# Kernel optimization log

Hardware: AMD Instinct MI355X
Metric: run time of the kernel (lower is better)

## Reference

```python
"""Hybrid bidirectional encoder block (Hymba-style parallel head groups).

Each layer: sandwich RMSNorm around (a) a token-mixing sub-layer whose single
combined input projection is partitioned between a bidirectional RWKV-7 time
mixer (16 heads x 64) and a Conformer convolution module (1024 channels),
whose outputs are concatenated into one output projection, and (b) a dense
squared-ReLU MLP (4*D_MODEL).

Inputs : x_prompt (BATCH, SEQ, D_MODEL), x_sample (DEC_BATCH, DEC_SEQ, D_MODEL),
         per-layer weights stacked on a leading DEPTH axis.
Outputs: (y_prompt (BATCH, SEQ, D_MODEL), y_sample (DEC_BATCH, DEC_SEQ, D_MODEL)).
"""
import jax, jax.numpy as jnp
from jax import lax

D_MODEL = 2048
BATCH = 2
SEQ = 8192
DEPTH = 1
DEC_BATCH = 1
DEC_SEQ = 8192

D_RWKV = D_MODEL // 2
D_CONV = D_MODEL - D_RWKV
HEAD_DIM = 64
N_HEADS = D_RWKV // HEAD_DIM
DECAY_LORA = 64
AAA_LORA = 64
GATE_LORA = 160
CONV_WIDTH = 31
CONV_HALF = CONV_WIDTH // 2
D_FF = 4 * D_MODEL
RMS_EPS = 1e-6
LN_EPS = 1e-5
GN_EPS = 64e-5
L2_EPS = 1e-12
RWKV_COLS = 3 * D_RWKV + 2 * DECAY_LORA + 2 * AAA_LORA + GATE_LORA
IN_COLS = RWKV_COLS + 2 * D_CONV


def _rms(x, g):
    xf = x.astype(jnp.float32)
    y = xf * lax.rsqrt(jnp.mean(xf * xf, axis=-1, keepdims=True) + RMS_EPS)
    return (y * g.astype(jnp.float32)).astype(x.dtype)


def _centred_shift(z, mu_prev, mu_next):
    zp = jnp.pad(z, ((0, 0), (1, 0), (0, 0)))[:, :-1]
    zn = jnp.pad(z, ((0, 0), (0, 1), (0, 0)))[:, 1:]
    return z + mu_prev * (zp - z) + mu_next * (zn - z)


def _wkv_scan(r, w, k, v, kk, a, reverse):
    B, T, H, N = r.shape

    def step(S, inp):
        r_t, w_t, k_t, v_t, kk_t, a_t = inp
        sa = jnp.einsum('bhvk,bhk->bhv', S, kk_t)
        S = (S * w_t[:, :, None, :]
             - jnp.einsum('bhv,bhk->bhvk', sa, kk_t * a_t)
             + jnp.einsum('bhv,bhk->bhvk', v_t, k_t))
        y = jnp.einsum('bhvk,bhk->bhv', S, r_t)
        return S, y

    xs = tuple(jnp.swapaxes(t, 0, 1) for t in (r, w, k, v, kk, a))
    S0 = jnp.zeros((B, H, N, N), jnp.float32)
    _, y = lax.scan(step, S0, xs, reverse=reverse)
    return jnp.swapaxes(y, 0, 1)


def _heads(t):
    B, T, _ = t.shape
    return t.reshape(B, T, N_HEADS, HEAD_DIM)


def _rwkv_direction(r, k, v, kk, xw, xa, w0, w2, a0, a2, k_a, reverse):
    w_log = -jax.nn.softplus(-(w0 + jnp.tanh(xw) @ w2)) - 0.5
    w = jnp.exp(-jnp.exp(w_log))
    a = jax.nn.sigmoid(a0 + xa @ a2)
    k_mod = k * (1.0 + (a - 1.0) * k_a)
    return _wkv_scan(_heads(r), _heads(w), _heads(k_mod), _heads(v), kk, _heads(a), reverse)


def _layer(x, g_pre_mix, w_in, mu_prev, mu_next, w0_f, w2_f, w0_b, w2_b,
           a0_f, a2_f, a0_b, a2_b, g2, k_k, k_a, r_k, gn_w, gn_b,
           dw_w, dw_b, cln_w, cln_b, w_out, g_post_mix, g_pre_mlp,
           w_up, w_down, g_post_mlp):
    B, T, _ = x.shape
    h = _rms(x, g_pre_mix)
    z = h @ w_in
    z_rwkv = _centred_shift(z[..., :RWKV_COLS], mu_prev, mu_next).astype(jnp.float32)
    z_conv = z[..., RWKV_COLS:]

    o = 0
    r = z_rwkv[..., o:o + D_RWKV]; o += D_RWKV
    k = z_rwkv[..., o:o + D_RWKV]; o += D_RWKV
    v = z_rwkv[..., o:o + D_RWKV]; o += D_RWKV
    xw_f = z_rwkv[..., o:o + DECAY_LORA]; o += DECAY_LORA
    xw_b = z_rwkv[..., o:o + DECAY_LORA]; o += DECAY_LORA
    xa_f = z_rwkv[..., o:o + AAA_LORA]; o += AAA_LORA
    xa_b = z_rwkv[..., o:o + AAA_LORA]; o += AAA_LORA
    xg = z_rwkv[..., o:o + GATE_LORA]

    f32 = lambda t: t.astype(jnp.float32)
    g = jax.nn.sigmoid(xg) @ f32(g2)
    kk = _heads(k * f32(k_k))
    kk = kk / jnp.maximum(jnp.sqrt(jnp.sum(kk * kk, axis=-1, keepdims=True)), L2_EPS)

    y_f = _rwkv_direction(r, k, v, kk, xw_f, xa_f, f32(w0_f), f32(w2_f), f32(a0_f), f32(a2_f), f32(k_a), False)
    y_b = _rwkv_direction(r, k, v, kk, xw_b, xa_b, f32(w0_b), f32(w2_b), f32(a0_b), f32(a2_b), f32(k_a), True)
    y = y_f + y_b

    mu = jnp.mean(y, axis=-1, keepdims=True)
    var = jnp.mean(jnp.square(y - mu), axis=-1, keepdims=True)
    y = ((y - mu) * lax.rsqrt(var + GN_EPS)).reshape(B, T, D_RWKV) * f32(gn_w) + f32(gn_b)
    rh, kh, vh = _heads(r), _heads(k), _heads(v)
    bonus = (jnp.sum(rh * kh * f32(r_k), axis=-1, keepdims=True) * vh).reshape(B, T, D_RWKV)
    o_rwkv = ((y + bonus) * g).astype(x.dtype)

    u = z_conv[..., :D_CONV] * jax.nn.sigmoid(z_conv[..., D_CONV:])
    c = lax.conv_general_dilated(u, dw_w[:, None, :], window_strides=(1,),
                                 padding=((CONV_HALF, CONV_HALF),),
                                 dimension_numbers=('NWC', 'WIO', 'NWC'),
                                 feature_group_count=D_CONV) + dw_b
    cf = c.astype(jnp.float32)
    cm = jnp.mean(cf, axis=-1, keepdims=True)
    cv = jnp.mean(jnp.square(cf - cm), axis=-1, keepdims=True)
    cf = (cf - cm) * lax.rsqrt(cv + LN_EPS) * f32(cln_w) + f32(cln_b)
    o_conv = jax.nn.silu(cf).astype(x.dtype)

    mix = jnp.concatenate([o_rwkv, o_conv], axis=-1) @ w_out
    x = x + _rms(mix, g_post_mix)

    hm = _rms(x, g_pre_mlp)
    ff = jnp.square(jax.nn.relu(hm @ w_up)) @ w_down
    return x + _rms(ff, g_post_mlp)


def _trunk(x, weights):
    for l in range(DEPTH):
        x = _layer(x, *[p[l] for p in weights])
    return x


def setup_inputs(seed: int = 0) -> dict:
    key = jax.random.key(seed)
    ks = jax.random.split(key, 32)
    nrm = lambda k, shape, s: jax.random.normal(k, shape, jnp.float32) * s
    L = DEPTH
    return {
        "x_prompt": nrm(ks[0], (BATCH, SEQ, D_MODEL), 1.0),
        "x_sample": nrm(ks[1], (DEC_BATCH, DEC_SEQ, D_MODEL), 1.0),
        "g_pre_mix": 1.0 + nrm(ks[2], (L, D_MODEL), 0.02),
        "w_in": nrm(ks[3], (L, D_MODEL, IN_COLS), D_MODEL ** -0.5),
        "mu_prev": jax.random.uniform(ks[4], (L, RWKV_COLS), jnp.float32, 0.0, 0.5),
        "mu_next": jax.random.uniform(ks[5], (L, RWKV_COLS), jnp.float32, 0.0, 0.5),
        "w0_f": jax.random.uniform(ks[6], (L, D_RWKV), jnp.float32, -1.5, 0.5),
        "w2_f": nrm(ks[7], (L, DECAY_LORA, D_RWKV), 0.1 * DECAY_LORA ** -0.5),
        "w0_b": jax.random.uniform(ks[8], (L, D_RWKV), jnp.float32, -1.5, 0.5),
        "w2_b": nrm(ks[9], (L, DECAY_LORA, D_RWKV), 0.1 * DECAY_LORA ** -0.5),
        "a0_f": nrm(ks[10], (L, D_RWKV), 0.1),
        "a2_f": nrm(ks[11], (L, AAA_LORA, D_RWKV), 0.1 * AAA_LORA ** -0.5),
        "a0_b": nrm(ks[12], (L, D_RWKV), 0.1),
        "a2_b": nrm(ks[13], (L, AAA_LORA, D_RWKV), 0.1 * AAA_LORA ** -0.5),
        "g2": nrm(ks[14], (L, GATE_LORA, D_RWKV), GATE_LORA ** -0.5),
        "k_k": 0.85 + nrm(ks[15], (L, D_RWKV), 0.02),
        "k_a": 1.0 + nrm(ks[16], (L, D_RWKV), 0.02),
        "r_k": nrm(ks[17], (L, N_HEADS, HEAD_DIM), 0.1),
        "gn_w": 1.0 + nrm(ks[18], (L, D_RWKV), 0.02),
        "gn_b": nrm(ks[19], (L, D_RWKV), 0.01),
        "dw_w": nrm(ks[20], (L, CONV_WIDTH, D_CONV), CONV_WIDTH ** -0.5),
        "dw_b": nrm(ks[21], (L, D_CONV), 0.01),
        "cln_w": 1.0 + nrm(ks[22], (L, D_CONV), 0.02),
        "cln_b": nrm(ks[23], (L, D_CONV), 0.01),
        "w_out": nrm(ks[24], (L, D_MODEL, D_MODEL), D_MODEL ** -0.5),
        "g_post_mix": 1.0 + nrm(ks[25], (L, D_MODEL), 0.02),
        "g_pre_mlp": 1.0 + nrm(ks[26], (L, D_MODEL), 0.02),
        "w_up": nrm(ks[27], (L, D_MODEL, D_FF), D_MODEL ** -0.5),
        "w_down": nrm(ks[28], (L, D_FF, D_MODEL), D_FF ** -0.5),
        "g_post_mlp": 1.0 + nrm(ks[29], (L, D_MODEL), 0.02),
    }


def reference(x_prompt, x_sample, g_pre_mix, w_in, mu_prev, mu_next, w0_f, w2_f,
              w0_b, w2_b, a0_f, a2_f, a0_b, a2_b, g2, k_k, k_a, r_k, gn_w, gn_b,
              dw_w, dw_b, cln_w, cln_b, w_out, g_post_mix, g_pre_mlp, w_up,
              w_down, g_post_mlp):
    weights = (g_pre_mix, w_in, mu_prev, mu_next, w0_f, w2_f, w0_b, w2_b,
               a0_f, a2_f, a0_b, a2_b, g2, k_k, k_a, r_k, gn_w, gn_b,
               dw_w, dw_b, cln_w, cln_b, w_out, g_post_mix, g_pre_mlp,
               w_up, w_down, g_post_mlp)
    y_prompt = _trunk(x_prompt, weights)
    y_sample = _trunk(x_sample, weights)
    return (y_prompt, y_sample)
```

## Files before the change

### kernel.hip

```cpp
#include <hip/hip_runtime.h>
#include <hip/hip_cooperative_groups.h>
#include <cstdio>
#include <cstdint>
namespace cg = cooperative_groups;
namespace pg8 {
#define PG8_LAS __attribute__((address_space(3)))
typedef unsigned short bf16_t;
typedef short bf16x8 __attribute__((ext_vector_type(8)));
typedef float f32x4 __attribute__((ext_vector_type(4)));
typedef unsigned u32x4 __attribute__((ext_vector_type(4)));
constexpr int BM = 256, BK = 64, HALF = 128, HTB = HALF * BK * 2  , STAGE_BYTES = 8 * HTB, NXCD = 8, WGM = 8;

__host__ __device__ __forceinline__ int lds_byte(int r, int c) { const int st = (r >> 4) * 2 + (c >> 5), rr = r & 15, cc = c & 31, ob = rr * 64 + cc * 2; return st * 1024 + (ob ^ (((ob >> 9) & 1) << 5)); }
__host__ __device__ __forceinline__ void stage_rc(int b, int& R, int& C) { const int st = b / 1024, sb = b % 1024, swz = sb ^ (((sb >> 9) & 1) << 5); R = (st >> 1) * 16 + swz / 64; C = (st & 1) * 32 + (swz % 64) / 2; }
__host__ __device__ __forceinline__ int perm32(int rho) { const int n = rho >> 4, i = rho & 15; return 8 * (i >> 2) + 4 * n + (i & 3); }

struct Unit { int pm, pn; };
struct Gemm { const bf16_t* A; const bf16_t* Bt; int M, N, K; };

struct StaticOrder {
    int nM, nN, nwg, G, c;
    __host__ __device__ void init(int M, int N, int G_, int c_) { nM = M / BM; nN = N / BM; nwg = nM * nN; G = G_; c = c_; }
    __host__ __device__ bool next(int i, Unit& u) const {
        const long L = (long)i * G + c; if (L >= nwg) return false;
        int wgid = (int)L; { const int q = nwg / NXCD, r = nwg % NXCD, xcd = wgid % NXCD, off = wgid / NXCD; wgid = (xcd < r ? xcd * (q + 1) : r * (q + 1) + (xcd - r) * q) + off; }
        const int nig = WGM * nN, gid = wgid / nig, fm = gid * WGM, gsz = (nM - fm) < WGM ? (nM - fm) : WGM;
        u.pm = fm + ((wgid % nig) % gsz); u.pn = (wgid % nig) / gsz; return true;
    }
    __device__ __forceinline__ void a_ready(const Unit&) const {}
    __device__ __forceinline__ void done(const Unit&) const {}
};

__device__ __forceinline__ unsigned cvt_pk_bf16(float lo, float hi) { unsigned r; asm volatile("v_cvt_pk_bf16_f32 %0, %1, %2" : "=v"(r) : "v"(lo), "v"(hi)); return r; }
typedef float f32x2 __attribute__((ext_vector_type(2)));
template <int ACT> struct EpiBf16 {
    static constexpr bool PERM = true, AFTER_DRAIN = false;
    bf16_t* O; int ldc;
    __device__ __forceinline__ void operator()(const f32x4 (&acc)[2][2][4][2], const Unit& u, int wr, int wc, int fr, int fq) const {
        const int row0 = u.pm * BM + wr * 64 + fr; const int col0 = u.pn * BM + wc * 32 + 8 * fq;
#pragma unroll
        for (int ai = 0; ai < 2; ++ai)
#pragma unroll
            for (int m = 0; m < 4; ++m) { bf16_t* rowp = O + (size_t)(row0 + ai * HALF + m * 16) * ldc + col0;
#pragma unroll
                for (int bj = 0; bj < 2; ++bj) { f32x4 v0 = acc[ai][bj][m][0], v1 = acc[ai][bj][m][1];
                    if (ACT == 2) { const f32x4 z = (f32x4){0.f, 0.f, 0.f, 0.f}; v0 = __builtin_elementwise_max(v0, z); v1 = __builtin_elementwise_max(v1, z); v0 = v0 * v0; v1 = v1 * v1; }
                    u32x4 w; w.x = cvt_pk_bf16(v0[0], v0[1]); w.y = cvt_pk_bf16(v0[2], v0[3]); w.z = cvt_pk_bf16(v1[0], v1[1]); w.w = cvt_pk_bf16(v1[2], v1[3]);
                    *(u32x4*)(rowp + bj * HALF) = w; } }
    }
};

template <class Epi, class Sched, bool ALIGN_EPI = false, bool SP2 = false>
__device__ __forceinline__ void gemm_phase(PG8_LAS unsigned char* lds, const Gemm g, const Sched& S, const Epi& E) {
    const int tid = threadIdx.x, wid = __builtin_amdgcn_readfirstlane(tid >> 6), lane = tid & 63, wr = wid >> 2, wc = wid & 3, fr = lane & 15, fq = lane >> 4;
    const int K = g.K, nt = K / BK;
    unsigned voffA[2], voffB[2];
#pragma unroll
    for (int i = 0; i < 2; ++i) { int R, C; stage_rc(tid * 16 + i * 8192, R, C); const int Rb = Epi::PERM ? ((R & ~31) + perm32(R & 31)) : R;
        voffA[i] = (unsigned)(R * K + C) * 2u; voffB[i] = (unsigned)(Rb * K + C) * 2u; }
    const size_t kstep = (size_t)(BK * 2);
    const size_t hstep = (size_t)HALF * K * 2;
    const size_t tstep = 2 * hstep;
    const unsigned ldsw = (unsigned)wid * 1024u;
    const int aoff = lds_byte(wr * 64 + fr, fq * 8), boff = lds_byte(wc * 32 + fr, fq * 8);
#define PG8_SA(b, h) (((b) * 2 + (h)) * HTB)
#define PG8_SB(b, h) ((4 + (b) * 2 + (h)) * HTB)
#define PG8_STAGE(bufoff, gbase, voff) do { _Pragma("unroll") for (int _i = 0; _i < 2; ++_i) \
        __builtin_amdgcn_global_load_lds((const unsigned*)((const char*)(gbase) + (voff)[_i]), (PG8_LAS unsigned*)(lds + (bufoff) + ldsw + _i * 8192), 16, 0, 0); } while (0)
#define PG8_LDA(dst, b, h) do { _Pragma("unroll") for (int m = 0; m < 4; ++m) _Pragma("unroll") for (int k = 0; k < 2; ++k) dst[m][k] = *(const PG8_LAS bf16x8*)(lds + PG8_SA(b, h) + aoff + m * 2048 + k * 1024); } while (0)
#define PG8_LDB(dst, b, h) do { _Pragma("unroll") for (int n = 0; n < 2; ++n) _Pragma("unroll") for (int k = 0; k < 2; ++k) dst[n][k] = *(const PG8_LAS bf16x8*)(lds + PG8_SB(b, h) + boff + n * 2048 + k * 1024); } while (0)
#define PG8_MMA(ai, bj, At, Bt) do { __builtin_amdgcn_s_setprio(1); _Pragma("unroll") for (int m = 0; m < 4; ++m) _Pragma("unroll") for (int n = 0; n < 2; ++n) _Pragma("unroll") for (int k = 0; k < 2; ++k) \
        acc[ai][bj][m][n] = __builtin_amdgcn_mfma_f32_16x16x32_bf16(Bt[n][k], At[m][k], acc[ai][bj][m][n], 0, 0, 0); __builtin_amdgcn_s_setprio(0); } while (0)
#define PG8_WAIT_V(n) asm volatile("s_waitcnt vmcnt(" #n ")" ::: "memory")
#define PG8_WAIT_L(n) asm volatile("s_waitcnt lgkmcnt(" #n ")" ::: "memory")
#define PG8_BAR __builtin_amdgcn_s_barrier()
#define PG8_SCHED __builtin_amdgcn_sched_barrier(0)
    Unit cur, nxt; int ui = 0;
    if (!S.next(0, cur)) return;
    f32x4 acc[2][2][4][2];
#pragma unroll
    for (int a = 0; a < 2; ++a)
#pragma unroll
        for (int b = 0; b < 2; ++b)
#pragma unroll
            for (int m = 0; m < 4; ++m)
#pragma unroll
                for (int n = 0; n < 2; ++n) acc[a][b][m][n] = (f32x4){0.f, 0.f, 0.f, 0.f};
    bf16x8 At[4][2], B0[2][2], B1[2][2];
    const char* cA = (const char*)g.A + (size_t)cur.pm * tstep; const char* cB = (const char*)g.Bt + (size_t)cur.pn * tstep;
    S.a_ready(cur);
    if constexpr (SP2) {
        PG8_STAGE(PG8_SB(0, 0), cB, voffB); PG8_STAGE(PG8_SB(0, 1), cB + hstep, voffB); PG8_STAGE(PG8_SA(0, 0), cA, voffA); PG8_STAGE(PG8_SA(0, 1), cA + hstep, voffA);
        if (wr == 1) PG8_BAR;
        PG8_WAIT_V(2); PG8_BAR;
        PG8_STAGE(PG8_SB(1, 0), cB + kstep, voffB); PG8_STAGE(PG8_SA(1, 0), cA + kstep, voffA); PG8_STAGE(PG8_SB(1, 1), cB + hstep + kstep, voffB);
        PG8_WAIT_V(6); PG8_BAR;
    } else {
        PG8_STAGE(PG8_SB(0, 0), cB, voffB); PG8_STAGE(PG8_SA(0, 0), cA, voffA); PG8_STAGE(PG8_SB(0, 1), cB + hstep, voffB); PG8_STAGE(PG8_SA(0, 1), cA + hstep, voffA);
        if (wr == 1) PG8_BAR;
// ... 33 lines not shown
            PG8_LDB(B1, 1, 1); PG8_STAGE(PG8_SB(1, 0), b3, voffB);
            PG8_BAR; PG8_WAIT_L(0); PG8_MMA(0, 1, At, B1); PG8_BAR;
            PG8_LDA(At, 1, 1); PG8_STAGE(PG8_SA(1, 0), a3, voffA);
            PG8_BAR; PG8_WAIT_L(0); PG8_MMA(1, 0, At, B0); PG8_BAR; PG8_SCHED;
            PG8_STAGE(PG8_SB(1, 1), b3 + hstep, voffB);
            PG8_WAIT_V(6); PG8_BAR; PG8_MMA(1, 1, At, B1); PG8_BAR;
            }
        }
        if constexpr (ALIGN_EPI) { if (wr == 0) PG8_BAR; }
        if constexpr (!Epi::AFTER_DRAIN) { E(acc, cur, wr, wc, fr, fq); S.done(cur); }
        if (!has_next) break;
#pragma unroll
        for (int a = 0; a < 2; ++a)
#pragma unroll
            for (int b = 0; b < 2; ++b)
#pragma unroll
                for (int m = 0; m < 4; ++m)
#pragma unroll
                    for (int n = 0; n < 2; ++n) acc[a][b][m][n] = (f32x4){0.f, 0.f, 0.f, 0.f};
        cur = nxt; cA = nA; cB = nB; ++ui;
        if constexpr (ALIGN_EPI) { if (wr == 1) PG8_BAR; }
    }
    PG8_WAIT_V(0);
    if constexpr (!ALIGN_EPI) { if (wr == 0) PG8_BAR; }
    PG8_BAR;
    if constexpr (Epi::AFTER_DRAIN) { E.fused(acc, cur, wr, wc, fr, fq, lds, wid, lane); S.done(cur); }
#undef PG8_SA
#undef PG8_SB
#undef PG8_STAGE
#undef PG8_LDA
#undef PG8_LDB
#undef PG8_MMA
#undef PG8_WAIT_V
#undef PG8_WAIT_L
#undef PG8_BAR
#undef PG8_SCHED
}
}

#define GAS __attribute__((address_space(1)))
#define LAS __attribute__((address_space(3)))
typedef unsigned short bf16;
typedef unsigned v4u __attribute__((ext_vector_type(4)));
typedef unsigned v2u __attribute__((ext_vector_type(2)));
typedef float f32x4 __attribute__((ext_vector_type(4)));
typedef float f32x2 __attribute__((ext_vector_type(2)));
typedef short bf16x8 __attribute__((ext_vector_type(8)));
typedef _Float16 h2 __attribute__((ext_vector_type(2)));
#define LDS_WAIT() asm volatile("s_waitcnt lgkmcnt(0)" ::: "memory")

constexpr int NWAVES = 8;
constexpr int NTOK = 24576, SEQ = 8192, DM = 2048, DR = 1024, DFF = 8192;
constexpr int ZLD = 5632, ZC_CA = 3072, ZC_CB = 4096, ZC_L = 5120;
constexpr size_t MiB = 1u << 20;
constexpr size_t WS_WIN = 0, WS_WOUT = 22 * MiB, WS_WUP = 30 * MiB, WS_WDN = 62 * MiB, WS_SMALL = 94 * MiB, WS_XL = 95 * MiB, WS_XG = 107 * MiB,
                 WS_BONUS = 115 * MiB, WS_H = 118 * MiB, WS_Z = 214 * MiB, WS_END = 478 * MiB;
constexpr size_t SM_G2T = 0, SM_W2TF = 384 * 1024, SM_W2TB = 512 * 1024, SM_A2TF = 640 * 1024, SM_A2TB = 768 * 1024;
constexpr size_t WS_YF = WS_Z, WS_YB = WS_Z + 96 * MiB, WS_MIX = WS_Z, WS_U = WS_Z, WS_FF = WS_Z + 128 * MiB;
constexpr size_t OUT_RS = 0, OUT_KS = 48 * MiB, OUT_VS = 96 * MiB, OUT_KK = 144 * MiB;
constexpr int LDS_BYTES = 147456, MISC_OFF = 131072 + 320;
constexpr size_t WS_CTL = 117 * MiB, CTL_BYTES = 16384;

struct Args { const float* in[30]; float* out; unsigned char* ws; int ph_lo, ph_hi; };

__device__ __forceinline__ float lo2f(unsigned u) { return __uint_as_float(u << 16); }
__device__ __forceinline__ float hi2f(unsigned u) { return __uint_as_float(u & 0xffff0000u); }
__device__ __forceinline__ unsigned f2bf(float f) { unsigned u = __float_as_uint(f); return (u + 0x7fffu + ((u >> 16) & 1u)) >> 16; }
__device__ __forceinline__ unsigned pk2(float lo, float hi) { unsigned r; asm volatile("v_cvt_pk_bf16_f32 %0, %1, %2" : "=v"(r) : "v"(lo), "v"(hi)); return r; }
__device__ __forceinline__ float fsigmoid(float x) { return __builtin_amdgcn_rcpf(1.f + __builtin_amdgcn_exp2f(-1.44269504f * x)); }
__device__ __forceinline__ float ftanh(float x) { return 1.f - 2.f * __builtin_amdgcn_rcpf(1.f + __builtin_amdgcn_exp2f(2.88539008f * x)); }
__device__ __forceinline__ float wave_sum(float v) {
#pragma unroll
    for (int o = 1; o < 64; o <<= 1) v += __shfl_xor(v, o);
    return v;
}
template <int CTRL> __device__ __forceinline__ float dppf(float x) { return __int_as_float(__builtin_amdgcn_update_dpp(0, __float_as_int(x), CTRL, 0xF, 0xF, true)); }
__device__ __forceinline__ float red8(float x) { x += dppf<0xB1>(x); x += dppf<0x4E>(x); x += dppf<0x141>(x); return x; }
__device__ __forceinline__ const float* xrow(const Args& a, int m) { return m < 16384 ? a.in[0] + (size_t)m * DM : a.in[1] + (size_t)(m - 16384) * DM; }

__device__ __forceinline__ void tr_item(const float* W, int ldw, int k0, int sc0, bf16* WT, int ldt, int dr0, LAS float* scr, int lane) {
#pragma unroll 8
    for (int i = 0; i < 32; ++i) { const int kk = 2 * i + (lane >> 5); scr[kk * 33 + (lane & 31)] = W[(size_t)(k0 + kk) * ldw + sc0 + (lane & 31)]; }
    LDS_WAIT(); asm volatile("" ::: "memory");
    const int c = lane & 7;
#pragma unroll
    for (int j = 0; j < 4; ++j) { const int n = (lane >> 3) + 8 * j; const LAS float* s = scr + (8 * c) * 33 + n;
        v4u o; o.x = pk2(s[0 * 33], s[1 * 33]); o.y = pk2(s[2 * 33], s[3 * 33]); o.z = pk2(s[4 * 33], s[5 * 33]); o.w = pk2(s[6 * 33], s[7 * 33]);
        *(v4u*)(WT + (size_t)(dr0 + n) * ldt + k0 + 8 * c) = o; }
    LDS_WAIT(); asm volatile("" ::: "memory");
}
__device__ __forceinline__ void rms_row_bf16(const float* xr_, const float* g, bf16* orow, int lane) {
    const f32x4* xr = (const f32x4*)xr_ + lane; const f32x4* gr = (const f32x4*)g + lane;
    f32x4 v[8]; float s = 0.f;
#pragma unroll
    for (int j = 0; j < 8; ++j) { v[j] = xr[64 * j]; s += (v[j].x * v[j].x + v[j].y * v[j].y) + (v[j].z * v[j].z + v[j].w * v[j].w); }
    const float rstd = 1.f / sqrtf(wave_sum(s) * (1.f / DM) + 1e-6f);
    v2u* o8 = (v2u*)orow + lane;
#pragma unroll
    for (int j = 0; j < 8; ++j) { const f32x4 gg = gr[64 * j]; v2u o; o.x = pk2(v[j].x * rstd * gg.x, v[j].y * rstd * gg.y); o.y = pk2(v[j].z * rstd * gg.z, v[j].w * rstd * gg.w); o8[64 * j] = o; }
}
__device__ __forceinline__ void p0_prologue(const Args& a, LAS unsigned char* lds, int gw, int NGW, int wave, int lane) {
    unsigned char* ws = a.ws;
    LAS float* scr = (LAS float*)(lds + wave * 16384);
    bf16* WIN = (bf16*)(ws + WS_WIN); bf16* WOUT = (bf16*)(ws + WS_WOUT); bf16* WUP = (bf16*)(ws + WS_WUP); bf16* WDN = (bf16*)(ws + WS_WDN);
    constexpr int I_IN = 32 * 173, I_OUT = 32 * 64, I_UP = 32 * 256, I_DN = 128 * 64, I_S = 32;
    constexpr int NITEMS = I_IN + I_OUT + I_UP + I_DN + 4 * I_S;
    for (int it = gw; it < NITEMS; it += NGW) {
        int r = it;
        if (r < I_IN) { const int kb = r / 173, nb = r % 173, sc0 = nb * 32; const int dr0 = sc0 < 3072 ? sc0 : (sc0 < 3488 ? ZC_L + (sc0 - 3072) : ZC_CA + (sc0 - 3488));
            tr_item(a.in[3], 5536, kb * 64, sc0, WIN, DM, dr0, scr, lane); continue; } r -= I_IN;
        if (r < I_OUT) { tr_item(a.in[24], DM, (r / 64) * 64, (r % 64) * 32, WOUT, DM, (r % 64) * 32, scr, lane); continue; } r -= I_OUT;
        if (r < I_UP) { tr_item(a.in[27], DFF, (r / 256) * 64, (r % 256) * 32, WUP, DM, (r % 256) * 32, scr, lane); continue; } r -= I_UP;
        if (r < I_DN) { tr_item(a.in[28], DM, (r / 64) * 64, (r % 64) * 32, WDN, DFF, (r % 64) * 32, scr, lane); continue; } r -= I_DN;
        { const int which = r / I_S, nb = r % I_S; const float* src = which == 0 ? a.in[7] : which == 1 ? a.in[9] : which == 2 ? a.in[11] : a.in[13];
          bf16* dst = (bf16*)(ws + WS_SMALL + (which == 0 ? SM_W2TF : which == 1 ? SM_W2TB : which == 2 ? SM_A2TF : SM_A2TB));
          tr_item(src, DR, 0, nb * 32, dst, 64, nb * 32, scr, lane); }
    }
    { const int gt = gw * 64 + lane, NGT = NGW * 64;
      v4u zz = {0u, 0u, 0u, 0u}; v4u* zp = (v4u*)(WIN + (size_t)5536 * DM);
      for (int i = gt; i < 96 * DM / 8; i += NGT) zp[i] = zz;
      bf16* G2T = (bf16*)(ws + WS_SMALL + SM_G2T); const float* g2 = a.in[14];
      for (int i = gt; i < 160 * 1024; i += NGT) { const int k = i >> 10, n = i & 1023; G2T[n * 160 + k] = (bf16)f2bf(g2[i]); } }
    bf16* H = (bf16*)(ws + WS_H);
    for (int m = gw; m < NTOK; m += NGW) rms_row_bf16(xrow(a, m), a.in[2], H + (size_t)m * DM, lane);
}

__device__ __forceinline__ void shift_phase(const Args& a, int gw, int NGW, int lane) {
    unsigned char* ws = a.ws;
    const bf16* Z = (const bf16*)(ws + WS_Z);
    bf16* RS = (bf16*)((unsigned char*)a.out + OUT_RS); bf16* KS = (bf16*)((unsigned char*)a.out + OUT_KS);
    bf16* VS = (bf16*)((unsigned char*)a.out + OUT_VS); bf16* KK = (bf16*)((unsigned char*)a.out + OUT_KK);
    bf16* XL = (bf16*)(ws + WS_XL); bf16* XG = (bf16*)(ws + WS_XG); float* BONUS = (float*)(ws + WS_BONUS);
    const float* mup = a.in[4]; const float* mun = a.in[5]; const float* k_k = a.in[15]; const float* r_k = a.in[17];
    const int hp2 = lane >> 5, n2 = (lane & 31) * 2;
    for (int m = gw; m < NTOK; m += NGW) {
        const int t = m & (SEQ - 1); const bool hp = t > 0, hn = t < SEQ - 1;
        const bf16* z0 = Z + (size_t)m * ZLD; const bf16* zp = z0 - ZLD; const bf16* zn = z0 + ZLD;
#pragma unroll 2
        for (int hh = 0; hh < 8; ++hh) {
            const int c = (hh * 2 + hp2) * 64 + n2;
            float s[3][2];
#pragma unroll
            for (int ar = 0; ar < 3; ++ar) { const int col = ar * 1024 + c;
                const unsigned zc = *(const unsigned*)(z0 + col); const unsigned zpv = hp ? *(const unsigned*)(zp + col) : 0u; const unsigned znv = hn ? *(const unsigned*)(zn + col) : 0u;
                const f32x2 mp = *(const f32x2*)(mup + col), mn = *(const f32x2*)(mun + col);
                const float x0 = lo2f(zc), x1 = hi2f(zc);
                s[ar][0] = x0 + mp.x * (lo2f(zpv) - x0) + mn.x * (lo2f(znv) - x0);
                s[ar][1] = x1 + mp.y * (hi2f(zpv) - x1) + mn.y * (hi2f(znv) - x1); }
            const f32x2 kkw = *(const f32x2*)(k_k + c), rkw = *(const f32x2*)(r_k + c);
            const float kr0 = s[1][0] * kkw.x, kr1 = s[1][1] * kkw.y;
            float ss = kr0 * kr0 + kr1 * kr1, bs = s[0][0] * s[1][0] * rkw.x + s[0][1] * s[1][1] * rkw.y;
#pragma unroll
            for (int o = 1; o < 32; o <<= 1) { ss += __shfl_xor(ss, o); bs += __shfl_xor(bs, o); }
            const float inv = 1.f / fmaxf(sqrtf(ss), 1e-12f);
            const size_t o = (size_t)m * DR + c;
            *(unsigned*)(RS + o) = pk2(s[0][0], s[0][1]); *(unsigned*)(KS + o) = pk2(s[1][0], s[1][1]);
            *(unsigned*)(VS + o) = pk2(s[2][0], s[2][1]); *(unsigned*)(KK + o) = pk2(kr0 * inv, kr1 * inv);
            if ((lane & 31) == 0) BONUS[m * 16 + hh * 2 + hp2] = bs;
        }
#pragma unroll
        for (int p = 0; p < 7; ++p) { const int j = p * 64 + lane;
            if (j < 416) { const int col = ZC_L + j, og = 3072 + j;
                const float x0 = lo2f(z0[col]); const float xp = hp ? lo2f(zp[col]) : 0.f; const float xn = hn ? lo2f(zn[col]) : 0.f;
                const float sv = x0 + mup[og] * (xp - x0) + mun[og] * (xn - x0);
                if (j < 128) XL[(size_t)m * 256 + j] = (bf16)f2bf(ftanh(sv));
                else if (j < 256) XL[(size_t)m * 256 + j] = (bf16)f2bf(sv);
                else XG[(size_t)m * 160 + (j - 256)] = (bf16)f2bf(fsigmoid(sv)); } }
    }
}

#define TR_STAGE(D_, N_) { const bool up_ = (lane & (D_)) != 0; _Pragma("unroll") for (int i_ = 0; i_ < (N_) / 2; ++i_) { \
    const float keep_ = up_ ? vals[i_ + (N_) / 2] : vals[i_]; const float send_ = up_ ? vals[i_] : vals[i_ + (N_) / 2]; vals[i_] = keep_ + __shfl_xor(send_, (D_)); } }
__device__ __forceinline__ void conv_phase(const Args& a, unsigned char* lds, int tid, int wave, int lane) {
    unsigned char* ws = a.ws;
    const bf16* Z = (const bf16*)(ws + WS_Z); bf16* MIXIN = (bf16*)(ws + WS_H);
    h2* utile = (h2*)lds;
    float* part = (float*)(lds + 126976);
    f32x2* stats = (f32x2*)(lds + 126976 + 2048);
    const float* dw_w = a.in[20]; const float* dw_b = a.in[21]; const float* cln_w = a.in[22]; const float* cln_b = a.in[23];
    const int cp = tid;
    for (int unit = blockIdx.x; unit < NTOK / 32; unit += gridDim.x) {
        const int m0 = unit * 32, t0 = m0 & (SEQ - 1);
        for (int idx = tid; idx < 62 * 512; idx += 512) { const int row = idx >> 9, c2 = idx & 511; const int t = t0 - 15 + row;
            h2 u = {(_Float16)0.f, (_Float16)0.f};
            if (t >= 0 && t < SEQ) { const bf16* zr = Z + (size_t)(m0 - 15 + row) * ZLD; const unsigned za = *(const unsigned*)(zr + ZC_CA + 2 * c2), zb = *(const unsigned*)(zr + ZC_CB + 2 * c2);
                u.x = (_Float16)(lo2f(za) * fsigmoid(lo2f(zb))); u.y = (_Float16)(hi2f(za) * fsigmoid(hi2f(zb))); }
            utile[idx] = u; }
        __syncthreads();
        f32x2 w[31];
#pragma unroll
        for (int j = 0; j < 31; ++j) w[j] = *(const f32x2*)(dw_w + j * 1024 + 2 * cp);
        const f32x2 bias = *(const f32x2*)(dw_b + 2 * cp);
        f32x2 out[32];
#pragma unroll
        for (int tb = 0; tb < 4; ++tb) {
            f32x2 acc[8];
#pragma unroll
            for (int o = 0; o < 8; ++o) acc[o] = bias;
#pragma unroll
            for (int jj = 0; jj < 38; ++jj) { const h2 uh = utile[(tb * 8 + jj) * 512 + cp]; const f32x2 u = {(float)uh.x, (float)uh.y};
#pragma unroll
                for (int o = 0; o < 8; ++o) { const int j = jj - o; if (j >= 0 && j < 31) acc[o] = u * w[j] + acc[o]; } }
#pragma unroll
            for (int o = 0; o < 8; ++o) out[tb * 8 + o] = acc[o];
            asm volatile("" ::: "memory");
        }
        float vals[64];
#pragma unroll
        for (int t = 0; t < 32; ++t) { vals[2 * t] = out[t].x + out[t].y; vals[2 * t + 1] = out[t].x * out[t].x + out[t].y * out[t].y; }
        TR_STAGE(32, 64) TR_STAGE(16, 32) TR_STAGE(8, 16) TR_STAGE(4, 8) TR_STAGE(2, 4) TR_STAGE(1, 2)
        part[wave * 64 + lane] = vals[0];
        __syncthreads();
        if (tid < 32) { float s = 0.f, q = 0.f;
#pragma unroll
            for (int wv = 0; wv < 8; ++wv) { s += part[wv * 64 + 2 * tid]; q += part[wv * 64 + 2 * tid + 1]; }
            const float mean = s * (1.f / 1024.f); const float var = q * (1.f / 1024.f) - mean * mean;
            stats[tid] = (f32x2){mean, 1.f / sqrtf(var + 1e-5f)}; }
        __syncthreads();
        const f32x2 lw = *(const f32x2*)(cln_w + 2 * cp), lb = *(const f32x2*)(cln_b + 2 * cp);
#pragma unroll
        for (int t = 0; t < 32; ++t) { const f32x2 st = stats[t];
            const float y0 = (out[t].x - st.x) * st.y * lw.x + lb.x, y1 = (out[t].y - st.x) * st.y * lw.y + lb.y;
            *(unsigned*)(MIXIN + (size_t)(m0 + t) * DM + DR + 2 * cp) = pk2(y0 * fsigmoid(y0), y1 * fsigmoid(y1)); }
        __syncthreads();
    }
}

constexpr int SC_LD = 68, SC_ARR = 32 * SC_LD, SC_ARR4 = SC_ARR / 4, SC_BUF = (5 * SC_ARR + SC_LD) * 4;
struct ScanOps { f32x4 q0, q1, a0, a1, m0, m1, r0, r1; float vv; };
__device__ __forceinline__ void ld_ops(ScanOps& o, const float* cb, int i, int ks, int rr) {
    const f32x4* p = (const f32x4*)(cb + i * SC_LD + ks * 8);
    o.q0 = p[0]; o.q1 = p[1]; o.a0 = p[SC_ARR4]; o.a1 = p[SC_ARR4 + 1]; o.m0 = p[2 * SC_ARR4]; o.m1 = p[2 * SC_ARR4 + 1]; o.r0 = p[3 * SC_ARR4]; o.r1 = p[3 * SC_ARR4 + 1];
    o.vv = cb[4 * SC_ARR + i * SC_LD + rr];
}
__device__ __forceinline__ void scan_phase(const Args& a, unsigned char* lds, int wave, int lane) {
    if (blockIdx.x >= 192) return;
    unsigned char* ws = a.ws;
    const int scan = blockIdx.x >> 1, half = blockIdx.x & 1, dir = scan & 1, sh = scan >> 1, seq = sh >> 4, h = sh & 15;
    const size_t row0 = (size_t)seq * SEQ;
    const bf16* RS = (const bf16*)((unsigned char*)a.out + OUT_RS); const bf16* KS = (const bf16*)((unsigned char*)a.out + OUT_KS);
    const bf16* VS = (const bf16*)((unsigned char*)a.out + OUT_VS); const bf16* KK = (const bf16*)((unsigned char*)a.out + OUT_KK);
    const bf16* XL = (const bf16*)(ws + WS_XL);
    float* Y = (float*)(ws + (dir ? WS_YB : WS_YF));
    constexpr int NCH = SEQ / 32;
    const int ks = lane & 7, rr = half * 32 + (wave & 3) * 8 + (lane >> 3);
    f32x2 S0 = {0.f, 0.f}, S1 = S0, S2 = S0, S3 = S0;
    float* ybase = Y + row0 * DR + h * 64 + rr;
    const int pw = wave & 3, fr = lane & 15, fq = lane >> 4, cl = pw * 16 + fq * 4, gcol = h * 64 + cl;
    bf16x8 Bw0, Bw1, Ba0, Ba1; f32x4 w0v, a0v, kav;
    {
        const bf16* W2T = (const bf16*)(ws + WS_SMALL + (dir ? SM_W2TB : SM_W2TF)); const bf16* A2T = (const bf16*)(ws + WS_SMALL + (dir ? SM_A2TB : SM_A2TF));
        const size_t bo = (size_t)(h * 64 + pw * 16 + fr) * 64 + fq * 8;
        Bw0 = *(const bf16x8*)(W2T + bo); Bw1 = *(const bf16x8*)(W2T + bo + 32); Ba0 = *(const bf16x8*)(A2T + bo); Ba1 = *(const bf16x8*)(A2T + bo + 32);
        w0v = *(const f32x4*)((dir ? a.in[8] : a.in[6]) + gcol); a0v = *(const f32x4*)((dir ? a.in[12] : a.in[10]) + gcol); kav = *(const f32x4*)(a.in[16] + gcol);
    }
    for (int c = 0; c <= NCH; ++c) {
        if (wave >= 4) {
            if (c < NCH) {
                float* cb = (float*)(lds + (c & 1) * SC_BUF);
                f32x4 off = {0.f, 0.f, 0.f, 0.f};
#pragma unroll
                for (int mt = 0; mt < 2; ++mt) {
                    const int i = mt * 16 + fr, step = c * 32 + i, t = dir ? (SEQ - 1 - step) : step; const size_t m = row0 + t;
                    const bf16* xl = XL + m * 256 + dir * 64 + fq * 8;
                    const bf16x8 At0 = *(const bf16x8*)(xl), At1 = *(const bf16x8*)(xl + 32), Aa0 = *(const bf16x8*)(xl + 128), Aa1 = *(const bf16x8*)(xl + 160);
                    const size_t go = m * DR + gcol;
                    const v2u r4 = *(const v2u*)(RS + go), k4 = *(const v2u*)(KS + go), v4 = *(const v2u*)(VS + go), q4 = *(const v2u*)(KK + go);
                    f32x4 aw = {0.f, 0.f, 0.f, 0.f}, aa = aw;
                    aw = __builtin_amdgcn_mfma_f32_16x16x32_bf16(Bw0, At0, aw, 0, 0, 0); aw = __builtin_amdgcn_mfma_f32_16x16x32_bf16(Bw1, At1, aw, 0, 0, 0);
                    aa = __builtin_amdgcn_mfma_f32_16x16x32_bf16(Ba0, Aa0, aa, 0, 0, 0); aa = __builtin_amdgcn_mfma_f32_16x16x32_bf16(Ba1, Aa1, aa, 0, 0, 0);
                    const f32x4 rv = {lo2f(r4.x), hi2f(r4.x), lo2f(r4.y), hi2f(r4.y)}, kv = {lo2f(k4.x), hi2f(k4.x), lo2f(k4.y), hi2f(k4.y)};
                    const f32x4 vv = {lo2f(v4.x), hi2f(v4.x), lo2f(v4.y), hi2f(v4.y)}, qv = {lo2f(q4.x), hi2f(q4.x), lo2f(q4.y), hi2f(q4.y)};
                    f32x4 lw, cum, av, pm1, pin, pp;
#pragma unroll
                    for (int j = 0; j < 4; ++j) {
                        lw[j] = -0.87500596f * fsigmoid(w0v[j] + aw[j]); av[j] = fsigmoid(a0v[j] + aa[j]);
                        float x = lw[j]; x += dppf<0x111>(x); x += dppf<0x112>(x); x += dppf<0x114>(x); x += dppf<0x118>(x);
                        cum[j] = x + off[j];
                        pm1[j] = __builtin_amdgcn_exp2f(cum[j] - lw[j]); pin[j] = __builtin_amdgcn_exp2f(-cum[j]); pp[j] = __builtin_amdgcn_exp2f(cum[j]);
                    }
                    if (mt == 0) {
#pragma unroll
                        for (int j = 0; j < 4; ++j) off[j] = __shfl(cum[j], (lane & 48) | 15);
                    }
                    f32x4* dst = (f32x4*)(cb + i * SC_LD + cl);
                    dst[0] = qv * pm1; dst[SC_ARR4] = qv * av * pin; dst[2 * SC_ARR4] = kv * (1.f + (av - 1.f) * kav) * pin; dst[3 * SC_ARR4] = rv * pp; dst[4 * SC_ARR4] = vv;
                    if (i == 31) *(f32x4*)(cb + 5 * SC_ARR + cl) = pp;
                }
            }
// ... 146 lines not shown
        __builtin_amdgcn_s_sleep(1);
        if ((++sp & 255u) == 0u) { if (xb_ld(&bar[XB_TMO])) break; if (sp > XB_SPIN_CAP) { atomicAdd(&bar[XB_TMO], 1u); break; } }
    }
    nloc = mine > 0u ? mine : 1u; nx = cnt > 0u ? cnt : 1u;
}

__device__ __forceinline__ void xcd_barrier(const XcdBarrier& b) {
    asm volatile("s_waitcnt vmcnt(0)" ::: "memory");
    __syncthreads();
    if (threadIdx.x == 0) {
        unsigned* bar = b.bar;
        __builtin_amdgcn_s_waitcnt(0);
        unsigned nloc = b.st[0], nx = b.st[1];
        if (nloc == 0u) { xcd_barrier_complete(bar, b.x, nloc, nx); b.st[0] = nloc; b.st[1] = nx; }
        const unsigned old = xb_add(&bar[XB_XSUB(b.x)], 1u);
        const unsigned gen = old / nloc;
        if (old + 1u == (gen + 1u) * nloc) {
            __builtin_amdgcn_fence(__ATOMIC_RELEASE, "agent");
            asm volatile("s_waitcnt vmcnt(0)" ::: "memory");
            const unsigned og = xb_add(&bar[XB_TOP], 1u);
            const unsigned tg = og / nx;
            if (og + 1u == (tg + 1u) * nx) xb_add(&bar[XB_TOPGEN], 1u);
            else XB_SPIN(xb_ld(&bar[XB_TOPGEN]) == tg, bar);
            __builtin_amdgcn_fence(__ATOMIC_ACQUIRE, "agent");
            xb_add(&bar[XB_XGEN(b.x)], 1u);
            asm volatile("s_waitcnt vmcnt(0)" ::: "memory");
        } else {
            XB_SPIN(xb_ld(&bar[XB_XGEN(b.x)]) == gen, bar);
            __builtin_amdgcn_fence(__ATOMIC_ACQUIRE, "agent");
            asm volatile("s_waitcnt vmcnt(0)" ::: "memory");
        }
    }
    __syncthreads();
}

__global__ void __launch_bounds__(NWAVES * 64, 2) hymba_fwd(Args args) {
    extern __shared__ __attribute__((aligned(16))) unsigned char lds[];
    cg::grid_group grid = cg::this_grid();
    LAS unsigned char* ldsl = (LAS unsigned char*)lds;
    const int tid = threadIdx.x, lane = tid & 63, wave = __builtin_amdgcn_readfirstlane(tid >> 6);
    const int G = gridDim.x, gw = blockIdx.x * NWAVES + wave, NGW = G * NWAVES;
    unsigned char* ws = args.ws;
    const int lo = args.ph_lo, hi = args.ph_hi;
    if (tid < 32) ((volatile LAS unsigned*)(ldsl + MISC_OFF))[tid] = 0u;
    __syncthreads();
    const XcdBarrier xbar = xcd_barrier_post((unsigned*)(ws + WS_CTL), (volatile LAS unsigned*)(ldsl + MISC_OFF) + 8);
#define IN(k) (lo <= (k) && (k) < hi)
#define SEAM(k) do { if (IN(k) && IN((k) + 1)) { if ((k) == 0) grid.sync(); else xcd_barrier(xbar); } } while (0)
    typedef pg8::EpiBf16<0> E0; typedef pg8::EpiBf16<2> E2;
    if (IN(0)) { p0_prologue(args, ldsl, gw, NGW, wave, lane); }
    SEAM(0);
#ifndef NO_G1
    if (IN(1)) { pg8::Gemm g{(const bf16*)(ws + WS_H), (const bf16*)(ws + WS_WIN), NTOK, ZLD, DM}; pg8::StaticOrder S; S.init(NTOK, ZLD, G, (int)blockIdx.x);
        E0 E{(bf16*)(ws + WS_Z), ZLD}; pg8::gemm_phase<E0, pg8::StaticOrder, true, true>(ldsl, g, S, E); }
#endif
    SEAM(1);
    if (IN(2)) {
#ifndef NO_SHIFT
 shift_phase(args, gw, NGW, lane);
#endif
#ifndef NO_CONV
 conv_phase(args, lds, tid, wave, lane);
#endif
 }
    SEAM(2);
    if (IN(3)) {
#ifndef NO_SCAN
 scan_phase(args, lds, wave, lane);
#ifdef PROBE_SCAN2
 __syncthreads(); scan_phase(args, lds, wave, lane);
#endif
#endif
 }
    SEAM(3);
    if (IN(4)) {
#ifndef NO_POST
 post_phase(args, wave, lane);
#endif
 }
    SEAM(4);
#ifndef NO_G5
    if (IN(5)) { pg8::Gemm g{(const bf16*)(ws + WS_H), (const bf16*)(ws + WS_WOUT), NTOK, DM, DM}; pg8::StaticOrder S; S.init(NTOK, DM, G, (int)blockIdx.x);
        E0 E{(bf16*)(ws + WS_MIX), DM}; pg8::gemm_phase<E0, pg8::StaticOrder, true, true>(ldsl, g, S, E); }
#endif
    SEAM(5);
    if (IN(6)) { mid_rows(args, gw, NGW, lane); }
    SEAM(6);
#ifndef NO_G7
    if (IN(7)) {
#pragma unroll
        for (int s = 0; s < 3; ++s) {
            { pg8::Gemm g{(const bf16*)(ws + WS_H) + (size_t)s * SEQ * DM, (const bf16*)(ws + WS_WUP), SEQ, DFF, DM}; pg8::StaticOrder S; S.init(SEQ, DFF, G, (int)blockIdx.x);
              E2 E{(bf16*)(ws + WS_U), DFF}; pg8::gemm_phase<E2, pg8::StaticOrder, true, true>(ldsl, g, S, E); }
            xcd_barrier(xbar);
            { pg8::Gemm g{(const bf16*)(ws + WS_U), (const bf16*)(ws + WS_WDN), SEQ, DM, DFF}; pg8::StaticOrder S; S.init(SEQ, DM, G, (int)blockIdx.x);
              E0 E{(bf16*)(ws + WS_FF) + (size_t)s * SEQ * DM, DM}; pg8::gemm_phase<E0, pg8::StaticOrder, true, true>(ldsl, g, S, E); }
            if (s < 2) xcd_barrier(xbar);
        }
    }
#endif
    SEAM(7);
    if (IN(8)) { final_rows(args, gw, NGW, lane); }
#undef IN
#undef SEAM
}

extern "C" void kernel_launch(void* const* d_in, const int* in_sizes, int n_in, void* d_out, int out_size, void* d_ws, size_t ws_size, hipStream_t stream) {
    static int grid = 0;
    if (grid == 0) {
        if (n_in != 30 || ws_size < WS_END) { fprintf(stderr, "kernel_launch: unexpected n_in %d / ws %zu\n", n_in, ws_size); grid = -1; return; }
        int dev = 0, cus = 0, per_cu = 0;
        hipGetDevice(&dev); hipDeviceGetAttribute(&cus, hipDeviceAttributeMultiprocessorCount, dev);
        if (hipFuncSetAttribute((const void*)hymba_fwd, hipFuncAttributeMaxDynamicSharedMemorySize, LDS_BYTES) != hipSuccess) { fprintf(stderr, "kernel_launch: hipFuncSetAttribute failed\n"); grid = -1; return; }
        hipOccupancyMaxActiveBlocksPerMultiprocessor(&per_cu, (const void*)hymba_fwd, NWAVES * 64, LDS_BYTES);
        (void)hipGetLastError();
// ... 21 lines not shown
```

Baseline: 3.790 ms.

## Overlap conv module and MLP weight transposes with the RWKV scan phase

The first GEMM's output is split into two buffers, one for the RWKV/mixer columns and one for the conv columns, so the conv data no longer shares space with the scan outputs. Blocks beyond the 192 that run the scan now do the conv module and the MLP weight transposes during the scan phase, rather than before it (conv) and in the prologue (weights). This aims to fill the idle blocks during the latency-bound scan and to shorten the earlier phases. It uses more workspace memory, and the scan blocks may now compete with these extra workers for memory bandwidth.

```diff
diff --git a/kernel.hip b/kernel.hip
--- a/kernel.hip
+++ b/kernel.hip
@@ -45,6 +45,25 @@
 #pragma unroll
                 for (int bj = 0; bj < 2; ++bj) { f32x4 v0 = acc[ai][bj][m][0], v1 = acc[ai][bj][m][1];
                     if (ACT == 2) { const f32x4 z = (f32x4){0.f, 0.f, 0.f, 0.f}; v0 = __builtin_elementwise_max(v0, z); v1 = __builtin_elementwise_max(v1, z); v0 = v0 * v0; v1 = v1 * v1; }
+                    u32x4 w; w.x = cvt_pk_bf16(v0[0], v0[1]); w.y = cvt_pk_bf16(v0[2], v0[3]); w.z = cvt_pk_bf16(v1[0], v1[1]); w.w = cvt_pk_bf16(v1[2], v1[3]);
+                    *(u32x4*)(rowp + bj * HALF) = w; } }
+    }
+};
+
+
+struct EpiZ {
+    static constexpr bool PERM = true, AFTER_DRAIN = false;
+    bf16_t* ZM; bf16_t* ZC;
+    __device__ __forceinline__ void operator()(const f32x4 (&acc)[2][2][4][2], const Unit& u, int wr, int wc, int fr, int fq) const {
+        const int pn = u.pn; bf16_t* O; int ldc, colt;
+        if (pn < 12) { O = ZM; ldc = 3584; colt = pn * BM; } else if (pn < 20) { O = ZC; ldc = 2048; colt = (pn - 12) * BM; } else { O = ZM; ldc = 3584; colt = 3072 + (pn - 20) * BM; }
+        const int row0 = u.pm * BM + wr * 64 + fr; const int col0 = colt + wc * 32 + 8 * fq;
+#pragma unroll
+        for (int ai = 0; ai < 2; ++ai)
+#pragma unroll
+            for (int m = 0; m < 4; ++m) { bf16_t* rowp = O + (size_t)(row0 + ai * HALF + m * 16) * ldc + col0;
+#pragma unroll
+                for (int bj = 0; bj < 2; ++bj) { const f32x4 v0 = acc[ai][bj][m][0], v1 = acc[ai][bj][m][1];
                     u32x4 w; w.x = cvt_pk_bf16(v0[0], v0[1]); w.y = cvt_pk_bf16(v0[2], v0[3]); w.z = cvt_pk_bf16(v1[0], v1[1]); w.w = cvt_pk_bf16(v1[2], v1[3]);
                     *(u32x4*)(rowp + bj * HALF) = w; } }
     }
@@ -184,11 +203,12 @@
 constexpr int NWAVES = 8;
 constexpr int NTOK = 24576, SEQ = 8192, DM = 2048, DR = 1024, DFF = 8192;
 constexpr int ZLD = 5632, ZC_CA = 3072, ZC_CB = 4096, ZC_L = 5120;
+constexpr int ZMLD = 3584, ZM_L = 3072, ZCLD = 2048;
 constexpr size_t MiB = 1u << 20;
 constexpr size_t WS_WIN = 0, WS_WOUT = 22 * MiB, WS_WUP = 30 * MiB, WS_WDN = 62 * MiB, WS_SMALL = 94 * MiB, WS_XL = 95 * MiB, WS_XG = 107 * MiB,
-                 WS_BONUS = 115 * MiB, WS_H = 118 * MiB, WS_Z = 214 * MiB, WS_END = 478 * MiB;
+                 WS_BONUS = 115 * MiB, WS_H = 118 * MiB, WS_ZC = 214 * MiB, WS_ZM = 310 * MiB, WS_END = 502 * MiB;
 constexpr size_t SM_G2T = 0, SM_W2TF = 384 * 1024, SM_W2TB = 512 * 1024, SM_A2TF = 640 * 1024, SM_A2TB = 768 * 1024;
-constexpr size_t WS_YF = WS_Z, WS_YB = WS_Z + 96 * MiB, WS_MIX = WS_Z, WS_U = WS_Z, WS_FF = WS_Z + 128 * MiB;
+constexpr size_t WS_YF = WS_ZM, WS_YB = WS_ZM + 96 * MiB, WS_MIX = WS_ZC, WS_U = WS_ZC, WS_FF = WS_ZC + 128 * MiB;
 constexpr size_t OUT_RS = 0, OUT_KS = 48 * MiB, OUT_VS = 96 * MiB, OUT_KK = 144 * MiB;
 constexpr int LDS_BYTES = 147456, MISC_OFF = 131072 + 320;
 constexpr size_t WS_CTL = 117 * MiB, CTL_BYTES = 16384;
@@ -234,16 +254,14 @@
 __device__ __forceinline__ void p0_prologue(const Args& a, LAS unsigned char* lds, int gw, int NGW, int wave, int lane) {
     unsigned char* ws = a.ws;
     LAS float* scr = (LAS float*)(lds + wave * 16384);
-    bf16* WIN = (bf16*)(ws + WS_WIN); bf16* WOUT = (bf16*)(ws + WS_WOUT); bf16* WUP = (bf16*)(ws + WS_WUP); bf16* WDN = (bf16*)(ws + WS_WDN);
-    constexpr int I_IN = 32 * 173, I_OUT = 32 * 64, I_UP = 32 * 256, I_DN = 128 * 64, I_S = 32;
-    constexpr int NITEMS = I_IN + I_OUT + I_UP + I_DN + 4 * I_S;
+    bf16* WIN = (bf16*)(ws + WS_WIN); bf16* WOUT = (bf16*)(ws + WS_WOUT);
+    constexpr int I_IN = 32 * 173, I_OUT = 32 * 64, I_S = 32;
+    constexpr int NITEMS = I_IN + I_OUT + 4 * I_S;
     for (int it = gw; it < NITEMS; it += NGW) {
         int r = it;
         if (r < I_IN) { const int kb = r / 173, nb = r % 173, sc0 = nb * 32; const int dr0 = sc0 < 3072 ? sc0 : (sc0 < 3488 ? ZC_L + (sc0 - 3072) : ZC_CA + (sc0 - 3488));
             tr_item(a.in[3], 5536, kb * 64, sc0, WIN, DM, dr0, scr, lane); continue; } r -= I_IN;
         if (r < I_OUT) { tr_item(a.in[24], DM, (r / 64) * 64, (r % 64) * 32, WOUT, DM, (r % 64) * 32, scr, lane); continue; } r -= I_OUT;
-        if (r < I_UP) { tr_item(a.in[27], DFF, (r / 256) * 64, (r % 256) * 32, WUP, DM, (r % 256) * 32, scr, lane); continue; } r -= I_UP;
-        if (r < I_DN) { tr_item(a.in[28], DM, (r / 64) * 64, (r % 64) * 32, WDN, DFF, (r % 64) * 32, scr, lane); continue; } r -= I_DN;
         { const int which = r / I_S, nb = r % I_S; const float* src = which == 0 ? a.in[7] : which == 1 ? a.in[9] : which == 2 ? a.in[11] : a.in[13];
           bf16* dst = (bf16*)(ws + WS_SMALL + (which == 0 ? SM_W2TF : which == 1 ? SM_W2TB : which == 2 ? SM_A2TF : SM_A2TB));
           tr_item(src, DR, 0, nb * 32, dst, 64, nb * 32, scr, lane); }
@@ -256,10 +274,21 @@
     bf16* H = (bf16*)(ws + WS_H);
     for (int m = gw; m < NTOK; m += NGW) rms_row_bf16(xrow(a, m), a.in[2], H + (size_t)m * DM, lane);
 }
+__device__ __forceinline__ void p0_mlp_weights(const Args& a, LAS unsigned char* lds, int gw, int NGW, int wave, int lane) {
+    unsigned char* ws = a.ws;
+    LAS float* scr = (LAS float*)(lds + wave * 16384);
+    bf16* WUP = (bf16*)(ws + WS_WUP); bf16* WDN = (bf16*)(ws + WS_WDN);
+    constexpr int I_UP = 32 * 256, I_DN = 128 * 64;
+    for (int it = gw; it < I_UP + I_DN; it += NGW) {
+        int r = it;
+        if (r < I_UP) { tr_item(a.in[27], DFF, (r / 256) * 64, (r % 256) * 32, WUP, DM, (r % 256) * 32, scr, lane); continue; } r -= I_UP;
+        tr_item(a.in[28], DM, (r / 64) * 64, (r % 64) * 32, WDN, DFF, (r % 64) * 32, scr, lane);
+    }
+}
 
 __device__ __forceinline__ void shift_phase(const Args& a, int gw, int NGW, int lane) {
     unsigned char* ws = a.ws;
-    const bf16* Z = (const bf16*)(ws + WS_Z);
+    const bf16* Z = (const bf16*)(ws + WS_ZM);
     bf16* RS = (bf16*)((unsigned char*)a.out + OUT_RS); bf16* KS = (bf16*)((unsigned char*)a.out + OUT_KS);
     bf16* VS = (bf16*)((unsigned char*)a.out + OUT_VS); bf16* KK = (bf16*)((unsigned char*)a.out + OUT_KK);
     bf16* XL = (bf16*)(ws + WS_XL); bf16* XG = (bf16*)(ws + WS_XG); float* BONUS = (float*)(ws + WS_BONUS);
@@ -267,7 +296,7 @@
     const int hp2 = lane >> 5, n2 = (lane & 31) * 2;
     for (int m = gw; m < NTOK; m += NGW) {
         const int t = m & (SEQ - 1); const bool hp = t > 0, hn = t < SEQ - 1;
-        const bf16* z0 = Z + (size_t)m * ZLD; const bf16* zp = z0 - ZLD; const bf16* zn = z0 + ZLD;
+        const bf16* z0 = Z + (size_t)m * ZMLD; const bf16* zp = z0 - ZMLD; const bf16* zn = z0 + ZMLD;
 #pragma unroll 2
         for (int hh = 0; hh < 8; ++hh) {
             const int c = (hh * 2 + hp2) * 64 + n2;
@@ -292,7 +321,7 @@
         }
 #pragma unroll
         for (int p = 0; p < 7; ++p) { const int j = p * 64 + lane;
-            if (j < 416) { const int col = ZC_L + j, og = 3072 + j;
+            if (j < 416) { const int col = ZM_L + j, og = 3072 + j;
                 const float x0 = lo2f(z0[col]); const float xp = hp ? lo2f(zp[col]) : 0.f; const float xn = hn ? lo2f(zn[col]) : 0.f;
                 const float sv = x0 + mup[og] * (xp - x0) + mun[og] * (xn - x0);
                 if (j < 128) XL[(size_t)m * 256 + j] = (bf16)f2bf(ftanh(sv));
@@ -303,19 +332,19 @@
 
 #define TR_STAGE(D_, N_) { const bool up_ = (lane & (D_)) != 0; _Pragma("unroll") for (int i_ = 0; i_ < (N_) / 2; ++i_) { \
     const float keep_ = up_ ? vals[i_ + (N_) / 2] : vals[i_]; const float send_ = up_ ? vals[i_] : vals[i_ + (N_) / 2]; vals[i_] = keep_ + __shfl_xor(send_, (D_)); } }
-__device__ __forceinline__ void conv_phase(const Args& a, unsigned char* lds, int tid, int wave, int lane) {
+__device__ __forceinline__ void conv_phase(const Args& a, unsigned char* lds, int tid, int wave, int lane, int u0, int ustride) {
     unsigned char* ws = a.ws;
-    const bf16* Z = (const bf16*)(ws + WS_Z); bf16* MIXIN = (bf16*)(ws + WS_H);
+    const bf16* Z = (const bf16*)(ws + WS_ZC); bf16* MIXIN = (bf16*)(ws + WS_H);
     h2* utile = (h2*)lds;
     float* part = (float*)(lds + 126976);
     f32x2* stats = (f32x2*)(lds + 126976 + 2048);
     const float* dw_w = a.in[20]; const float* dw_b = a.in[21]; const float* cln_w = a.in[22]; const float* cln_b = a.in[23];
     const int cp = tid;
-    for (int unit = blockIdx.x; unit < NTOK / 32; unit += gridDim.x) {
+    for (int unit = u0; unit < NTOK / 32; unit += ustride) {
         const int m0 = unit * 32, t0 = m0 & (SEQ - 1);
         for (int idx = tid; idx < 62 * 512; idx += 512) { const int row = idx >> 9, c2 = idx & 511; const int t = t0 - 15 + row;
             h2 u = {(_Float16)0.f, (_Float16)0.f};
-            if (t >= 0 && t < SEQ) { const bf16* zr = Z + (size_t)(m0 - 15 + row) * ZLD; const unsigned za = *(const unsigned*)(zr + ZC_CA + 2 * c2), zb = *(const unsigned*)(zr + ZC_CB + 2 * c2);
+            if (t >= 0 && t < SEQ) { const bf16* zr = Z + (size_t)(m0 - 15 + row) * ZCLD; const unsigned za = *(const unsigned*)(zr + 2 * c2), zb = *(const unsigned*)(zr + 1024 + 2 * c2);
                 u.x = (_Float16)(lo2f(za) * fsigmoid(lo2f(zb))); u.y = (_Float16)(hi2f(za) * fsigmoid(hi2f(zb))); }
             utile[idx] = u; }
         __syncthreads();
@@ -366,7 +395,12 @@
     o.vv = cb[4 * SC_ARR + i * SC_LD + rr];
 }
 __device__ __forceinline__ void scan_phase(const Args& a, unsigned char* lds, int wave, int lane) {
-    if (blockIdx.x >= 192) return;
+    if (blockIdx.x >= 192) {
+        const int wi = blockIdx.x - 192, nw = gridDim.x - 192;
+        conv_phase(a, lds, threadIdx.x, wave, lane, wi, nw);
+        p0_mlp_weights(a, (LAS unsigned char*)lds, wi * NWAVES + wave, nw * NWAVES, wave, lane);
+        return;
+    }
     unsigned char* ws = a.ws;
     const int scan = blockIdx.x >> 1, half = blockIdx.x & 1, dir = scan & 1, sh = scan >> 1, seq = sh >> 4, h = sh & 15;
     const size_t row0 = (size_t)seq * SEQ;
@@ -619,15 +653,12 @@
     SEAM(0);
 #ifndef NO_G1
     if (IN(1)) { pg8::Gemm g{(const bf16*)(ws + WS_H), (const bf16*)(ws + WS_WIN), NTOK, ZLD, DM}; pg8::StaticOrder S; S.init(NTOK, ZLD, G, (int)blockIdx.x);
-        E0 E{(bf16*)(ws + WS_Z), ZLD}; pg8::gemm_phase<E0, pg8::StaticOrder, true, true>(ldsl, g, S, E); }
+        pg8::EpiZ E{(bf16*)(ws + WS_ZM), (bf16*)(ws + WS_ZC)}; pg8::gemm_phase<pg8::EpiZ, pg8::StaticOrder, true, true>(ldsl, g, S, E); }
 #endif
     SEAM(1);
     if (IN(2)) {
 #ifndef NO_SHIFT
  shift_phase(args, gw, NGW, lane);
-#endif
-#ifndef NO_CONV
- conv_phase(args, lds, tid, wave, lane);
 #endif
  }
     SEAM(2);
```

Result: faster. 3.627 ms (-4.3%).
